# Performance work log

Hardware: AMD Instinct MI355X
Metric: run time of the kernel (lower is better)

## Reference

```python
"""Hybrid diffusion / flow-matching backbone layer over latent tokens with a context prefix.

Each layer: adaLN-modulated RMSNorm -> one combined input projection whose columns are split
into two parallel head groups (differential attention | grouped-query attention with q/k RMSNorm),
both with 2-D axial rotary positions on latent tokens, concatenated into one output projection;
then adaLN-modulated RMSNorm -> product-key single-neuron expert retrieval (PEER) channel mixer.
Context tokens share all layer weights, are modulated by the learned constant c_ctx, and read only
context keys; latent queries read all context keys plus all latent keys in one softmax.

Inputs:  x (BATCH, SEQ, D_MODEL), c (BATCH, D_MODEL), ctx (BATCH, CTX_LEN, D_MODEL), c_ctx (D_MODEL,)
Output:  (BATCH, SEQ, D_MODEL) final-RMSNorm latent stream.
"""
import math
import jax, jax.numpy as jnp
from jax import lax

D_MODEL = 1024
BATCH = 8
SEQ = 4096
DEPTH = 1

GRID_W = 64
CTX_LEN = 256
HEAD_DIM = 64
ROPE_THETA = 10000.0
NORM_EPS = 1e-6
Q_BLOCK = 128
DIFF_HEADS = 4
DIFF_V_DIM = 2 * HEAD_DIM
DIFF_WIDTH = DIFF_HEADS * DIFF_V_DIM
GQA_Q_HEADS = 8
GQA_KV_HEADS = 2
GQA_GROUP = GQA_Q_HEADS // GQA_KV_HEADS
GQA_WIDTH = GQA_Q_HEADS * HEAD_DIM
MIX_WIDTH = DIFF_WIDTH + GQA_WIDTH
GQA_KV_WIDTH = GQA_KV_HEADS * HEAD_DIM
IN_COLS = 3 * DIFF_WIDTH + GQA_WIDTH + 2 * GQA_KV_WIDTH
_IN_SPLITS = (DIFF_WIDTH, 2 * DIFF_WIDTH, 3 * DIFF_WIDTH,
              3 * DIFF_WIDTH + GQA_WIDTH, 3 * DIFF_WIDTH + GQA_WIDTH + GQA_KV_WIDTH)
PEER_HEADS = 8
PEER_N_KEYS = 128
PEER_N_EXPERTS = PEER_N_KEYS * PEER_N_KEYS
PEER_QUERY_DIM = 256
PEER_HALF = PEER_QUERY_DIM // 2
PEER_TOPK = 16
PEER_CHUNK = 128


def rmsnorm(x, g):
    xf = x.astype(jnp.float32)
    y = xf * lax.rsqrt(jnp.mean(xf * xf, axis=-1, keepdims=True) + NORM_EPS)
    return (y * g.astype(jnp.float32)).astype(x.dtype)


def modulate(h, shift, scale):
    return h * (1 + scale) + shift


def _rope_axis(x, pos):
    d = x.shape[-1]
    half = d // 2
    freqs = ROPE_THETA ** (-jnp.arange(half, dtype=jnp.float32) / half)
    ang = pos.astype(jnp.float32)[:, None] * freqs[None, :]
    shape = (1, x.shape[1]) + (1,) * (x.ndim - 3) + (half,)
    cos = jnp.cos(ang).reshape(shape).astype(x.dtype)
    sin = jnp.sin(ang).reshape(shape).astype(x.dtype)
    x1, x2 = x[..., :half], x[..., half:]
    return jnp.concatenate([x1 * cos - x2 * sin, x1 * sin + x2 * cos], axis=-1)


def rope2d(x):
    n = x.shape[1]
    rows = n // GRID_W
    row_pos = jnp.broadcast_to(jnp.arange(rows, dtype=jnp.int32)[:, None], (rows, GRID_W)).reshape(-1)
    col_pos = jnp.broadcast_to(jnp.arange(GRID_W, dtype=jnp.int32)[None, :], (rows, GRID_W)).reshape(-1)
    d = x.shape[-1] // 2
    return jnp.concatenate([_rope_axis(x[..., :d], row_pos), _rope_axis(x[..., d:], col_pos)], axis=-1)


def attend(q, k, v):
    """Bidirectional softmax attention swept in Q_BLOCK-query blocks.
    q (B, S, Hkv, G, d), k (B, L, Hkv, d), v (B, L, Hkv, dv) -> (B, S, Hkv, G, dv)."""
    B, S, Hk, G, d = q.shape
    nb = S // Q_BLOCK
    qb = q.reshape(B, nb, Q_BLOCK, Hk, G, d).swapaxes(0, 1)
    scale = d ** -0.5

    def one(qblk):
        s = jnp.einsum('bqhgd,bkhd->bhgqk', qblk, k, preferred_element_type=jnp.float32) * scale
        p = jax.nn.softmax(s, axis=-1).astype(v.dtype)
        return jnp.einsum('bhgqk,bkhe->bqhge', p, v)

    o = lax.map(one, qb)
    return o.swapaxes(0, 1).reshape(B, S, Hk, G, v.shape[-1])


def _mixer_heads(p):
    B, S, _ = p.shape
    dq, dk, dv, gq, gk, gv = jnp.split(p, _IN_SPLITS, axis=-1)
    return (dq.reshape(B, S, DIFF_HEADS, 2, HEAD_DIM),
            dk.reshape(B, S, DIFF_HEADS, 2, HEAD_DIM),
            dv.reshape(B, S, DIFF_HEADS, DIFF_V_DIM),
            gq.reshape(B, S, GQA_Q_HEADS, HEAD_DIM),
            gk.reshape(B, S, GQA_KV_HEADS, HEAD_DIM),
            gv.reshape(B, S, GQA_KV_HEADS, HEAD_DIM))


def _mix_queries(dq, gq, dk, dv, gk, gv, lam, lambda_init, subln_g, w_out):
    B, S = dq.shape[:2]
    o1 = attend(dq[:, :, :, 0, None, :], dk[:, :, :, 0, :], dv)
    o2 = attend(dq[:, :, :, 1, None, :], dk[:, :, :, 1, :], dv)
    od = (o1 - lam.astype(o1.dtype) * o2)[:, :, :, 0, :]
    od = rmsnorm(od, subln_g) * (1.0 - lambda_init)
    og = attend(gq.reshape(B, S, GQA_KV_HEADS, GQA_GROUP, HEAD_DIM), gk, gv)
    o = jnp.concatenate([od.reshape(B, S, DIFF_WIDTH), og.reshape(B, S, GQA_WIDTH)], axis=-1)
    return o @ w_out


def peer(h, w_q, subkeys, u, v):
    """Product-key retrieval of single-neuron experts. h (B, S, D) -> (B, S, D)."""
    B, S, D = h.shape
    xs = h.reshape(-1, PEER_CHUNK, D)

    def one(xc):
        C = xc.shape[0]
        q = (xc @ w_q).reshape(C, PEER_HEADS, 2, PEER_HALF)
        s = jnp.einsum('chpd,hpnd->chpn', q, subkeys, preferred_element_type=jnp.float32)
        sv, si = lax.top_k(s, PEER_TOPK)
        cand = sv[:, :, 0, :, None] + sv[:, :, 1, None, :]
        cand_id = si[:, :, 0, :, None] * PEER_N_KEYS + si[:, :, 1, None, :]
        best, pos = lax.top_k(cand.reshape(C, PEER_HEADS, PEER_TOPK * PEER_TOPK), PEER_TOPK)
        ids = jnp.take_along_axis(cand_id.reshape(C, PEER_HEADS, PEER_TOPK * PEER_TOPK), pos, axis=-1)
        g = jax.nn.softmax(best, axis=-1)
        ue = jnp.take(u, ids, axis=0)
        ve = jnp.take(v, ids, axis=0)
        a = jax.nn.gelu(jnp.einsum('cd,chkd->chk', xc, ue), approximate=False)
        return jnp.einsum('chk,chkd->cd', (g * a).astype(xc.dtype), ve)

    return lax.map(one, xs).reshape(B, S, D)


def setup_inputs(seed: int = 0) -> dict:
    key = jax.random.key(seed)
    ks = jax.random.split(key, 24)
    D = D_MODEL
    nrm = lambda k, shape, s: jax.random.normal(k, shape, jnp.float32) * s
    return {
        "x": nrm(ks[0], (BATCH, SEQ, D), 1.0),
        "c": nrm(ks[1], (BATCH, D), 1.0),
        "ctx": nrm(ks[2], (BATCH, CTX_LEN, D), 1.0),
        "c_ctx": nrm(ks[3], (D,), 1.0),
        "w_mod": nrm(ks[4], (DEPTH, D, 6 * D), 0.5 * D ** -0.5),
        "b_mod": nrm(ks[5], (DEPTH, 6 * D), 0.01),
        "norm1_g": 1.0 + nrm(ks[6], (DEPTH, D), 0.02),
        "norm2_g": 1.0 + nrm(ks[7], (DEPTH, D), 0.02),
        "w_in": nrm(ks[8], (DEPTH, D, IN_COLS), D ** -0.5),
        "w_out": nrm(ks[9], (DEPTH, MIX_WIDTH, D), MIX_WIDTH ** -0.5),
        "diff_lq1": nrm(ks[10], (DEPTH, HEAD_DIM), 0.1),
        "diff_lk1": nrm(ks[11], (DEPTH, HEAD_DIM), 0.1),
        "diff_lq2": nrm(ks[12], (DEPTH, HEAD_DIM), 0.1),
        "diff_lk2": nrm(ks[13], (DEPTH, HEAD_DIM), 0.1),
        "diff_subln_g": 1.0 + nrm(ks[14], (DEPTH, DIFF_V_DIM), 0.02),
        "gqa_q_norm_g": 1.0 + nrm(ks[15], (DEPTH, HEAD_DIM), 0.02),
        "gqa_k_norm_g": 1.0 + nrm(ks[16], (DEPTH, HEAD_DIM), 0.02),
        "peer_wq": nrm(ks[17], (DEPTH, D, PEER_HEADS * PEER_QUERY_DIM), D ** -0.5),
        "peer_subkeys": nrm(ks[18], (DEPTH, PEER_HEADS, 2, PEER_N_KEYS, PEER_HALF), PEER_HALF ** -0.5),
        "peer_u": nrm(ks[19], (DEPTH, PEER_N_EXPERTS, D), D ** -0.5),
        "peer_v": nrm(ks[20], (DEPTH, PEER_N_EXPERTS, D), (PEER_HEADS * PEER_TOPK) ** -0.5),
        "final_norm_g": 1.0 + nrm(ks[21], (D,), 0.02),
    }


def reference(x, c, ctx, c_ctx, w_mod, b_mod, norm1_g, norm2_g, w_in, w_out,
              diff_lq1, diff_lk1, diff_lq2, diff_lk2, diff_subln_g,
              gqa_q_norm_g, gqa_k_norm_g, peer_wq, peer_subkeys, peer_u, peer_v,
              final_norm_g):
    for i in range(DEPTH):
        last = i == DEPTH - 1
        lambda_init = 0.8 - 0.6 * math.exp(-0.3 * i)
        mod_x = (jax.nn.silu(c) @ w_mod[i] + b_mod[i])[:, None, :]
        mod_c = jax.nn.silu(c_ctx) @ w_mod[i] + b_mod[i]
        sh1x, sc1x, g1x, sh2x, sc2x, g2x = jnp.split(mod_x, 6, axis=-1)
        sh1c, sc1c, g1c, sh2c, sc2c, g2c = jnp.split(mod_c, 6, axis=-1)

        hx = modulate(rmsnorm(x, norm1_g[i]), sh1x, sc1x)
        hc = modulate(rmsnorm(ctx, norm1_g[i]), sh1c, sc1c)
        c_dq, c_dk, c_dv, c_gq, c_gk, c_gv = _mixer_heads(hc @ w_in[i])
        x_dq, x_dk, x_dv, x_gq, x_gk, x_gv = _mixer_heads(hx @ w_in[i])
        c_gq = rmsnorm(c_gq, gqa_q_norm_g[i])
        c_gk = rmsnorm(c_gk, gqa_k_norm_g[i])
        x_gq = rope2d(rmsnorm(x_gq, gqa_q_norm_g[i]))
        x_gk = rope2d(rmsnorm(x_gk, gqa_k_norm_g[i]))
        x_dq = rope2d(x_dq)
        x_dk = rope2d(x_dk)
        lam = (jnp.exp(jnp.sum(diff_lq1[i].astype(jnp.float32) * diff_lk1[i].astype(jnp.float32)))
               - jnp.exp(jnp.sum(diff_lq2[i].astype(jnp.float32) * diff_lk2[i].astype(jnp.float32)))
               + lambda_init)
        out_x = _mix_queries(x_dq, x_gq,
                             jnp.concatenate([c_dk, x_dk], axis=1),
                             jnp.concatenate([c_dv, x_dv], axis=1),
                             jnp.concatenate([c_gk, x_gk], axis=1),
                             jnp.concatenate([c_gv, x_gv], axis=1),
                             lam, lambda_init, diff_subln_g[i], w_out[i])
        if not last:
            out_c = _mix_queries(c_dq, c_gq, c_dk, c_dv, c_gk, c_gv,
                                 lam, lambda_init, diff_subln_g[i], w_out[i])
            ctx = ctx + g1c * out_c
        x = x + g1x * out_x

        hx2 = modulate(rmsnorm(x, norm2_g[i]), sh2x, sc2x)
        x = x + g2x * peer(hx2, peer_wq[i], peer_subkeys[i], peer_u[i], peer_v[i])
        if not last:
            hc2 = modulate(rmsnorm(ctx, norm2_g[i]), sh2c, sc2c)
            ctx = ctx + g2c * peer(hc2, peer_wq[i], peer_subkeys[i], peer_u[i], peer_v[i])
    return rmsnorm(x, final_norm_g)
```

## Files before the change

### kernel.hip

```cpp
#include <hip/hip_runtime.h>
#include <hip/hip_cooperative_groups.h>
#include <cstdio>
namespace cg = cooperative_groups;

typedef __attribute__((ext_vector_type(8))) short bf16x8;
typedef __attribute__((ext_vector_type(16))) float f32x16;
#define DI __device__ __forceinline__
#define MFMA(a, b, c) __builtin_amdgcn_mfma_f32_32x32x16_bf16((a), (b), (c), 0, 0, 0)

#define NB 8
#define SEQ 4096
#define CTX 256
#define LK 4352
#define DM 1024
#define NROWS_ALL 34816
#define NROWS_X 32768
#define INC 2304
#define EPS 1e-6f
#define NT 512
#define NW 8

#define WS_MOD   0ull
#define WS_ROPE  (WS_MOD + 221184ull)
#define WS_LAM   (WS_ROPE + 8192ull)
// ... 139 lines not shown
  const int lrow = tid >> 3, lch = tid & 7;
  uint4 x0, x1, x2, x3, x4, x5, y0, y1, y2, y3, y4, y5;
#pragma unroll
  for (int i = 0; i < 2; ++i)
#pragma unroll
    for (int j = 0; j < 2; ++j)
#pragma unroll
      for (int r = 0; r < 16; ++r) acc[i][j][r] = 0.f;
#define GPTR(R) (((R) * 64 < RA) ? gA + (size_t)(lrow + (R) * 64) * DM + lch * 8 : gB + (size_t)(lrow + (R) * 64 - RA) * DM + lch * 8)
#define G_LOAD(P, K0) { P##0 = *(const uint4*)(GPTR(0) + (K0)); P##1 = *(const uint4*)(GPTR(1) + (K0)); P##2 = *(const uint4*)(GPTR(2) + (K0)); \
                 P##3 = *(const uint4*)(GPTR(3) + (K0)); P##4 = *(const uint4*)(GPTR(4) + (K0)); P##5 = *(const uint4*)(GPTR(5) + (K0)); }
#define G_STORE(P, BUF) { short* d_ = lds + (BUF) * STG + lrow * GLD + lch * 8; \
                 *(uint4*)(d_) = P##0; *(uint4*)(d_ + 64 * GLD) = P##1; *(uint4*)(d_ + 128 * GLD) = P##2; *(uint4*)(d_ + 192 * GLD) = P##3; *(uint4*)(d_ + 256 * GLD) = P##4; *(uint4*)(d_ + 320 * GLD) = P##5; }
#define G_COMPUTE(BUF) { const short* fa = lds + (BUF) * STG + (64 * wa + fr) * GLD + h * 8; const short* fb = lds + (BUF) * STG + (RA + 64 * wb + fr) * GLD + h * 8; \
    _Pragma("unroll") for (int s = 0; s < 4; ++s) { \
      bf16x8 a0 = *(const bf16x8*)(fa + s * 16), a1 = *(const bf16x8*)(fa + 32 * GLD + s * 16); \
      bf16x8 b0 = *(const bf16x8*)(fb + s * 16), b1 = *(const bf16x8*)(fb + 32 * GLD + s * 16); \
      acc[0][0] = MFMA(a0, b0, acc[0][0]); acc[0][1] = MFMA(a0, b1, acc[0][1]); \
      acc[1][0] = MFMA(a1, b0, acc[1][0]); acc[1][1] = MFMA(a1, b1, acc[1][1]); } }
  G_LOAD(x, 0)
  G_STORE(x, 0)
  __syncthreads();
  const int fr = lane & 31, h = lane >> 5;
  G_LOAD(x, 64)
  G_LOAD(y, 128)
  for (int kt = 0; kt < 16; kt += 2) {
    G_COMPUTE(0)
    G_STORE(x, 1)
    __syncthreads();
    { const int k0 = (kt + 3 < 16 ? kt + 3 : 15) * 64; G_LOAD(x, k0) }
    G_COMPUTE(1)
    G_STORE(y, 0)
    __syncthreads();
    { const int k0 = (kt + 4 < 16 ? kt + 4 : 15) * 64; G_LOAD(y, k0) }
  }
#undef GPTR
#undef G_LOAD
#undef G_STORE
#undef G_COMPUTE
}

#define P0_MOD 192
#define P0_TR  1344
#define P0_CV  (32 + 8192)
#define P0_ITEMS (P0_MOD + P0_TR + P0_CV + 1)
DI float silu(float v) { return v / (1.f + __expf(-v)); }

DI void phase0(const Params& p, float* ldsf) {
  const int tid = threadIdx.x & 255, sb = threadIdx.x >> 8;
  ldsf += sb * 11520;
  for (int it0 = 2 * blockIdx.x; it0 < P0_ITEMS; it0 += 2 * gridDim.x) {
    const int it = it0 + sb;
    if (it >= P0_ITEMS) continue;
    if (it < P0_MOD) {
      for (int e = tid; e < 9 * 1024; e += 256) { float v = e < 8192 ? p.c[e] : p.c_ctx[e - 8192]; ldsf[e] = silu(v); }
      __syncthreads();
      const int col = tid & 31, kg = tid >> 5, n = it * 32 + col;
      float a[9];
#pragma unroll
      for (int r = 0; r < 9; ++r) a[r] = 0.f;
      for (int k = kg * 128; k < kg * 128 + 128; k += 16) {
        float w[16];
#pragma unroll
        for (int u = 0; u < 16; ++u) w[u] = p.w_mod[(size_t)(k + u) * 6144 + n];
#pragma unroll
        for (int u = 0; u < 16; ++u)
#pragma unroll
          for (int r = 0; r < 9; ++r) a[r] += ldsf[r * 1024 + k + u] * w[u];
      }
      float* red = ldsf + 9216;
#pragma unroll
      for (int r = 0; r < 9; ++r) red[(kg * 9 + r) * 32 + col] = a[r];
      __syncthreads();
      for (int idx = tid; idx < 288; idx += 256) {
        const int r = idx >> 5, cc = idx & 31; float s = 0.f;
#pragma unroll
        for (int g = 0; g < 8; ++g) s += red[(g * 9 + r) * 32 + cc];
        ((float*)(p.ws + WS_MOD))[r * 6144 + it * 32 + cc] = s + p.b_mod[it * 32 + cc];
      }
      __syncthreads();
    } else if (it < P0_MOD + P0_TR) {
      int t = it - P0_MOD; const float* src; unsigned short* dst; int N, nt_cnt;
      if (t < 576) { src = p.w_in; dst = (unsigned short*)(p.ws + WS_WIN); N = 2304; nt_cnt = 36; }
      else if (t < 832) { t -= 576; src = p.w_out; dst = (unsigned short*)(p.ws + WS_WOUT); N = 1024; nt_cnt = 16; }
      else { t -= 832; src = p.wq; dst = (unsigned short*)(p.ws + WS_WQ); N = 2048; nt_cnt = 32; }
      const int kt = t / nt_cnt, nt = t % nt_cnt;
      const int cc = tid & 63, r0 = tid >> 6;
#pragma unroll
      for (int j = 0; j < 16; ++j) { int r = r0 + 4 * j; ldsf[r * 65 + cc] = src[(size_t)(kt * 64 + r) * N + nt * 64 + cc]; }
      __syncthreads();
#pragma unroll
      for (int j = 0; j < 16; ++j) { int n = r0 + 4 * j; dst[(size_t)(nt * 64 + n) * 1024 + kt * 64 + cc] = (unsigned short)f2bf(ldsf[cc * 65 + n]); }
      __syncthreads();
    } else if (it < P0_MOD + P0_TR + 32) {
      const int t = it - P0_MOD - P0_TR; const float* src = p.sk; char* dst = p.ws + WS_SK;
#pragma unroll
      for (int j = 0; j < 4; ++j) {
        size_t idx = (size_t)t * 8192 + j * 2048 + tid * 8;
        float4 a = *(const float4*)(src + idx), b = *(const float4*)(src + idx + 4);
        uint4 o; o.x = pack2(a.x, a.y); o.y = pack2(a.z, a.w); o.z = pack2(b.x, b.y); o.w = pack2(b.z, b.w);
        *(uint4*)(dst + idx * 2) = o;
      }
    } else if (it < P0_MOD + P0_TR + P0_CV) {
      int t = it - P0_MOD - P0_TR - 32;
      const bool isv = t >= 4096; t &= 4095;
      const float* src = isv ? p.v : p.u;
      char* dst = p.ws + (isv ? WS_V : WS_U);
      float* sc = (float*)(p.ws + (isv ? WS_SV : WS_SU));
      const int lane = tid & 63, row = t * 4 + (tid >> 6);
      const float4* s4 = (const float4*)(src + (size_t)row * 1024);
      float4 q[4]; float am = 0.f;
#pragma unroll
      for (int j = 0; j < 4; ++j) { q[j] = s4[lane + 64 * j]; am = fmaxf(am, fmaxf(fmaxf(fabsf(q[j].x), fabsf(q[j].y)), fmaxf(fabsf(q[j].z), fabsf(q[j].w)))); }
#pragma unroll
      for (int o = 32; o > 0; o >>= 1) am = fmaxf(am, __shfl_xor(am, o));
      const float scl = am > 0.f ? 384.f / am : 1.f;
      uint4 o;
      unsigned* ow = (unsigned*)&o;
#pragma unroll
      for (int j = 0; j < 4; ++j) {
        int w = 0;
        w = __builtin_amdgcn_cvt_pk_fp8_f32(q[j].x * scl, q[j].y * scl, w, false);
        w = __builtin_amdgcn_cvt_pk_fp8_f32(q[j].z * scl, q[j].w * scl, w, true);
        ow[j] = (unsigned)w;
      }
#pragma unroll
      for (int j = 0; j < 4; ++j) ((unsigned*)(dst + (size_t)row * 1024))[lane + 64 * j] = ow[j];
      if (lane == 0) sc[row] = am > 0.f ? am / 384.f : 1.f;
    } else {
      float2* rt = (float2*)(p.ws + WS_ROPE);
      for (int e = tid; e < 1024; e += 256) {
        const int pos = e >> 4, fi = e & 15;
        float freq = powf(10000.f, -(float)fi / 16.f);
        float ang = (float)pos * freq;
        rt[e] = make_float2(cosf(ang), sinf(ang));
      }
      if (tid == 0) {
        float s1 = 0.f, s2 = 0.f;
        for (int i = 0; i < 64; ++i) { s1 += p.lq1[i] * p.lk1[i]; s2 += p.lq2[i] * p.lk2[i]; }
        *(float*)(p.ws + WS_LAM) = expf(s1) - expf(s2) + 0.2f;
      }
    }
  }
}

DI void prep_row(const float* __restrict__ src, const float* __restrict__ g, const float* __restrict__ sh, const float* __restrict__ sc, short* __restrict__ dst) {
  const int lane = threadIdx.x & 63;
  float4 v[4]; float ss = 0.f;
#pragma unroll
  for (int j = 0; j < 4; ++j) { v[j] = *(const float4*)(src + 4 * (lane + 64 * j)); ss += v[j].x * v[j].x + v[j].y * v[j].y + v[j].z * v[j].z + v[j].w * v[j].w; }
  ss = wave_sum(ss);
  const float rinv = rsqrtf(ss * (1.f / 1024.f) + EPS);
#pragma unroll
  for (int j = 0; j < 4; ++j) {
    const int d = 4 * (lane + 64 * j);
    float4 gg = *(const float4*)(g + d), s1 = *(const float4*)(sc + d), s0 = *(const float4*)(sh + d);
    float y0 = v[j].x * rinv * gg.x * (1.f + s1.x) + s0.x;
    float y1 = v[j].y * rinv * gg.y * (1.f + s1.y) + s0.y;
    float y2 = v[j].z * rinv * gg.z * (1.f + s1.z) + s0.z;
    float y3 = v[j].w * rinv * gg.w * (1.f + s1.w) + s0.w;
    uint2 o; o.x = pack2(y0, y1); o.y = pack2(y2, y3);
    *(uint2*)(dst + d) = o;
  }
}
DI void phase1(const Params& p) {
  const int wave = threadIdx.x >> 6;
  const float* mod = (const float*)(p.ws + WS_MOD);
  for (int g = blockIdx.x; g < NROWS_ALL / NW; g += gridDim.x) {
    const int r = g * NW + wave, b = r / LK, t = r % LK;
    const float* src = t < CTX ? p.ctx + ((size_t)b * CTX + t) * DM : p.x + ((size_t)b * SEQ + t - CTX) * DM;
    const float* m = mod + (t < CTX ? 8 : b) * 6144;
    prep_row(src, p.n1g, m, m + 1024, (short*)(p.ws + WS_HN) + (size_t)r * DM);
  }
}
DI void phase5(const Params& p) {
  const int wave = threadIdx.x >> 6;
  const float* mod = (const float*)(p.ws + WS_MOD);
  for (int g = blockIdx.x; g < NROWS_X / NW; g += gridDim.x) {
    const int r = g * NW + wave, b = r / SEQ;
    const float* m = mod + b * 6144;
    prep_row(p.out + (size_t)r * DM, p.n2g, m + 3072, m + 4096, (short*)(p.ws + WS_HN) + (size_t)r * DM);
  }
}

DI void phase2(const Params& p, short* lds) {
  const int tid = threadIdx.x, lane = tid & 63, wave = tid >> 6, fr = lane & 31, h = lane >> 5;
  const short* HN = (const short*)(p.ws + WS_HN);
  const short* WIN = (const short*)(p.ws + WS_WIN);
  const float2* rope = (const float2*)(p.ws + WS_ROPE);
  const int xcd = blockIdx.x & 7, slot = blockIdx.x >> 3, nslots = gridDim.x >> 3;
  for (int lt = slot; lt < 17 * 18; lt += nslots) {
    const int ct = lt % 18, rt = xcd + 8 * (lt / 18);
    const int b = rt / 17, trow = (rt % 17) * 256;
    const bool isctx = trow < CTX;
    const bool qtype = (ct < 4) || (ct >= 12 && ct < 16);
    if (isctx && qtype) continue;
    const bool vtype = (ct >= 8 && ct < 12) || ct == 17;
    f32x16 acc[2][2];
    const short* gTok = HN + (size_t)rt * 256 * DM;
    const short* gW = WIN + (size_t)ct * 128 * DM;
    if (vtype) {
      const int wa = wave >> 1, wb = wave & 1;
      gemm_ml8<4, 2>(gTok, gW, lds, acc);
#pragma unroll
      for (int tb = 0; tb < 2; ++tb)
#pragma unroll
        for (int ta = 0; ta < 2; ++ta)
#pragma unroll
          for (int A = 0; A < 2; ++A) {
            const f32x16& c = acc[ta][tb];
            *(bf16x8*)(lds + (64 * wb + 32 * tb + fr) * 264 + 64 * wa + 32 * ta + 16 * A + 8 * h) =
                pack8(c[8 * A], c[8 * A + 1], c[8 * A + 2], c[8 * A + 3], c[8 * A + 4], c[8 * A + 5], c[8 * A + 6], c[8 * A + 7]);
          }
      __syncthreads();
      {
        const int c32 = tid & 31;
#pragma unroll
        for (int it = 0; it < 8; ++it) {
          const int f = (tid >> 5) + 16 * it;
          short* rowp;
          if (ct == 17) rowp = (short*)(p.ws + WS_VGT) + ((size_t)(b * 2 + (f >> 6)) * 64 + (f & 63)) * LK;
          else rowp = (short*)(p.ws + WS_VDT) + ((size_t)(b * 4 + (ct - 8)) * 128 + f) * LK;
          *(uint4*)(rowp + trow + c32 * 8) = *(const uint4*)(lds + f * 264 + c32 * 8);
        }
      }
      __syncthreads();
    } else {
      const int wa = wave >> 2, wb = wave & 3;
      gemm_ml8<2, 4>(gW, gTok, lds, acc);
      const bool norm = ct >= 12;
      const float* gn = (ct == 16) ? p.gkn : p.gqn;
#pragma unroll
      for (int tb = 0; tb < 2; ++tb) {
        const int t = trow + 64 * wb + 32 * tb + fr;
        const int s = t - CTX;
        float v[2][16];
#pragma unroll
        for (int ta = 0; ta < 2; ++ta)
#pragma unroll
          for (int i = 0; i < 16; ++i) v[ta][i] = acc[ta][tb][i];
        if (norm) {
          float ss = 0.f;
#pragma unroll
          for (int ta = 0; ta < 2; ++ta)
#pragma unroll
            for (int i = 0; i < 16; ++i) ss += v[ta][i] * v[ta][i];
          ss += __shfl_xor(ss, 32);
          const float rinv = rsqrtf(ss * (1.f / 64.f) + EPS);
#pragma unroll
          for (int ta = 0; ta < 2; ++ta)
#pragma unroll
            for (int i = 0; i < 16; ++i) v[ta][i] *= rinv * gn[32 * ta + crow(i, h)];
        }
        if (!isctx) {
          const int pr = s >> 6, pc = s & 63;
#pragma unroll
          for (int ta = 0; ta < 2; ++ta) {
            const int pos = ta ? pc : pr;
#pragma unroll
            for (int i = 0; i < 8; ++i) {
              const float2 cs = rope[pos * 16 + crow(i, h)];
              const float x1 = v[ta][i], x2 = v[ta][i + 8];
              v[ta][i] = x1 * cs.x - x2 * cs.y;
              v[ta][i + 8] = x1 * cs.y + x2 * cs.x;
            }
          }
        }
        short* srow = lds + (64 * wb + 32 * tb + fr) * 136 + 64 * wa;
#pragma unroll
        for (int ta = 0; ta < 2; ++ta)
#pragma unroll
          for (int g = 0; g < 4; ++g) {
            uint2 o; o.x = pack2(v[ta][4 * g], v[ta][4 * g + 1]); o.y = pack2(v[ta][4 * g + 2], v[ta][4 * g + 3]);
            *(uint2*)(srow + 32 * ta + 8 * g + 4 * h) = o;
          }
      }
      __syncthreads();
      {
        const int c8 = tid & 7;
#pragma unroll
        for (int it = 0; it < 8; ++it) {
          const int rowid = (tid >> 3) + 64 * it, tl = rowid & 255, hsel = rowid >> 8;
          const int t = trow + tl, s = t - CTX;
          short* dst;
          if (ct < 4)       dst = (short*)(p.ws + WS_QD) + ((size_t)(b * 8 + ct * 2 + hsel) * SEQ + s) * 64;
          else if (ct < 8)  dst = (short*)(p.ws + WS_KD) + ((size_t)(b * 8 + (ct - 4) * 2 + hsel) * LK + t) * 64;
          else if (ct < 16) dst = (short*)(p.ws + WS_QG) + ((size_t)(b * 8 + (ct - 12) * 2 + hsel) * SEQ + s) * 64;
          else              dst = (short*)(p.ws + WS_KG) + ((size_t)(b * 2 + hsel) * LK + t) * 64;
          *(uint4*)(dst + c8 * 8) = *(const uint4*)(lds + tl * 136 + hsel * 64 + c8 * 8);
        }
      }
      __syncthreads();
    }
  }
}

DI float xhalf_max(float v) { float a = v, b = v; asm volatile("s_nop 1\n\tv_permlane32_swap_b32 %0, %1\n\ts_nop 1" : "+v"(a), "+v"(b)); return fmaxf(a, b); }
#define ALD 72
#define SM_C 0.18033688011112042f
#define SM_THR 8.0f
template <int DV>
DI void attn_run(const short* __restrict__ Qp, const short* __restrict__ Kp, const short* __restrict__ Vtp, short* lds, f32x16 (&O)[DV / 32]) {
  constexpr int NDV = DV / 32;
  constexpr int BUFSZ = (64 + 128) * ALD;
  const int tid = threadIdx.x, lane = tid & 63, wave = tid >> 6, fr = lane & 31, h = lane >> 5;
  bf16x8 qf[4];
#pragma unroll
  for (int s = 0; s < 4; ++s) qf[s] = *(const bf16x8*)(Qp + (size_t)(wave * 32 + fr) * 64 + s * 16 + h * 8);
#pragma unroll
  for (int d = 0; d < NDV; ++d)
#pragma unroll
    for (int i = 0; i < 16; ++i) O[d][i] = 0.f;
  float m = -1e30f, lsum = 0.f;
  const int lrow = tid >> 3, lch = tid & 7;
  uint4 kr0, vr0, vr1 = make_uint4(0, 0, 0, 0);
  const short* pK = Kp + (size_t)lrow * 64 + lch * 8;
  const short* pV = Vtp + (size_t)lrow * LK + lch * 8;
#define A_LOAD(K0) { kr0 = *(const uint4*)(pK + (size_t)(K0) * 64); vr0 = *(const uint4*)(pV + (K0)); \
                 if (NDV == 4) { vr1 = *(const uint4*)(pV + (size_t)64 * LK + (K0)); } }
#define A_STORE(DK) { short* dk_ = (DK) + lrow * ALD + lch * 8; short* dv_ = dk_ + 64 * ALD; \
                 *(uint4*)(dk_) = kr0; *(uint4*)(dv_) = vr0; if (NDV == 4) { *(uint4*)(dv_ + 64 * ALD) = vr1; } }
  A_LOAD(0)
  A_STORE(lds)
  __syncthreads();
  A_LOAD(64)
  for (int kt = 0; kt < 68; ++kt) {
    const int buf = kt & 1;
    const short* sK = lds + buf * BUFSZ;
    const short* sV = sK + 64 * ALD;
    f32x16 S[2];
    {
      bf16x8 kf[2][4];
#pragma unroll
      for (int j = 0; j < 2; ++j)
#pragma unroll
        for (int s = 0; s < 4; ++s) kf[j][s] = *(const bf16x8*)(sK + (32 * j + fr) * ALD + s * 16 + h * 8);
#pragma unroll
      for (int j = 0; j < 2; ++j)
#pragma unroll
        for (int i = 0; i < 16; ++i) S[j][i] = 0.f;
#pragma unroll
      for (int s = 0; s < 4; ++s)
#pragma unroll
        for (int j = 0; j < 2; ++j) S[j] = MFMA(kf[j][s], qf[s], S[j]);
    }
    float mx = S[0][0];
#pragma unroll
    for (int i = 1; i < 16; ++i) mx = fmaxf(mx, S[0][i]);
#pragma unroll
    for (int i = 0; i < 16; ++i) mx = fmaxf(mx, S[1][i]);
    mx = xhalf_max(mx);
    const float mc = mx * SM_C;
    if (__any(mc > m + SM_THR)) {
      const float mn = fmaxf(m, mc);
      const float alpha = __builtin_amdgcn_exp2f(m - mn);
      m = mn; lsum *= alpha;
#pragma unroll
      for (int d = 0; d < NDV; ++d)
#pragma unroll
        for (int i = 0; i < 16; ++i) O[d][i] *= alpha;
    }
#pragma unroll
    for (int j = 0; j < 2; ++j)
#pragma unroll
      for (int i = 0; i < 16; ++i) { float pv = __builtin_amdgcn_exp2f(S[j][i] * SM_C - m); S[j][i] = pv; lsum += pv; }
    bf16x8 pf[2][2];
#pragma unroll
    for (int j = 0; j < 2; ++j)
#pragma unroll
      for (int s = 0; s < 2; ++s)
        pf[j][s] = pack8(S[j][8 * s], S[j][8 * s + 1], S[j][8 * s + 2], S[j][8 * s + 3], S[j][8 * s + 4], S[j][8 * s + 5], S[j][8 * s + 6], S[j][8 * s + 7]);
#pragma unroll
    for (int dh = 0; dh < NDV / 2; ++dh) {
      bf16x8 vf[2][2][2];
#pragma unroll
      for (int dd = 0; dd < 2; ++dd)
#pragma unroll
        for (int j = 0; j < 2; ++j)
#pragma unroll
          for (int s = 0; s < 2; ++s) vf[dd][j][s] = *(const bf16x8*)(sV + (32 * (2 * dh + dd) + fr) * ALD + 32 * j + 16 * s + 8 * h);
#pragma unroll
      for (int j = 0; j < 2; ++j)
#pragma unroll
        for (int s = 0; s < 2; ++s)
#pragma unroll
          for (int dd = 0; dd < 2; ++dd) O[2 * dh + dd] = MFMA(vf[dd][j][s], pf[j][s], O[2 * dh + dd]);
    }
    A_STORE(lds + (buf ^ 1) * BUFSZ)
    __syncthreads();
    const int k0n = (kt < 66 ? kt + 2 : 67) * 64;
    A_LOAD(k0n)
  }
#undef A_LOAD
#undef A_STORE
  lsum += __shfl_xor(lsum, 32);
  const float inv = 1.f / lsum;
#pragma unroll
  for (int d = 0; d < NDV; ++d)
#pragma unroll
    for (int i = 0; i < 16; ++i) O[d][i] *= inv;
}

DI void attn_diff_item(const Params& p, short* lds, int b, int hd, int qb) {
  const int lane = threadIdx.x & 63, wave = threadIdx.x >> 6, fr = lane & 31, h = lane >> 5;
  const short* Vt = (const short*)(p.ws + WS_VDT) + (size_t)(b * 4 + hd) * 128 * LK;
  short* rowp = (short*)(p.ws + WS_OMIX) + ((size_t)b * SEQ + qb * 256 + wave * 32 + fr) * DM + hd * 128;
  {
    f32x16 O[4];
    attn_run<128>((const short*)(p.ws + WS_QD) + ((size_t)(b * 8 + hd * 2) * SEQ + qb * 256) * 64,
                  (const short*)(p.ws + WS_KD) + (size_t)(b * 8 + hd * 2) * LK * 64, Vt, lds, O);
#pragma unroll
    for (int d = 0; d < 4; ++d)
#pragma unroll
      for (int g = 0; g < 4; ++g) {
        uint2 o; o.x = pack2(O[d][4 * g], O[d][4 * g + 1]); o.y = pack2(O[d][4 * g + 2], O[d][4 * g + 3]);
        *(uint2*)(rowp + 32 * d + 8 * g + 4 * h) = o;
      }
  }
  f32x16 O[4];
  attn_run<128>((const short*)(p.ws + WS_QD) + ((size_t)(b * 8 + hd * 2 + 1) * SEQ + qb * 256) * 64,
                (const short*)(p.ws + WS_KD) + (size_t)(b * 8 + hd * 2 + 1) * LK * 64, Vt, lds, O);
  const float lam = *(const float*)(p.ws + WS_LAM);
  float ss = 0.f;
#pragma unroll
  for (int d = 0; d < 4; ++d)
#pragma unroll
    for (int g = 0; g < 4; ++g) {
      const uint2 o1 = *(const uint2*)(rowp + 32 * d + 8 * g + 4 * h);
      float a0 = bflo(o1.x) - lam * O[d][4 * g], a1 = bfhi(o1.x) - lam * O[d][4 * g + 1];
      float a2 = bflo(o1.y) - lam * O[d][4 * g + 2], a3 = bfhi(o1.y) - lam * O[d][4 * g + 3];
      O[d][4 * g] = a0; O[d][4 * g + 1] = a1; O[d][4 * g + 2] = a2; O[d][4 * g + 3] = a3;
      ss += a0 * a0 + a1 * a1 + a2 * a2 + a3 * a3;
    }
  ss += __shfl_xor(ss, 32);
  const float rinv = rsqrtf(ss * (1.f / 128.f) + EPS) * 0.8f;
#pragma unroll
  for (int d = 0; d < 4; ++d)
#pragma unroll
    for (int g = 0; g < 4; ++g) {
      const int dv = 32 * d + 8 * g + 4 * h;
      const float4 sg = *(const float4*)(p.subln + dv);
      uint2 o; o.x = pack2(O[d][4 * g] * rinv * sg.x, O[d][4 * g + 1] * rinv * sg.y);
      o.y = pack2(O[d][4 * g + 2] * rinv * sg.z, O[d][4 * g + 3] * rinv * sg.w);
      *(uint2*)(rowp + dv) = o;
    }
}
DI void attn_gqa2_item(const Params& p, short* lds, int b, int kvh, int pair, int qb) {
  constexpr int BUFSZ = (64 + 128) * ALD;
  const int tid = threadIdx.x, lane = tid & 63, wave = tid >> 6, fr = lane & 31, h = lane >> 5;
  const int qh0 = kvh * 4 + pair * 2;
  const short* Qp0 = (const short*)(p.ws + WS_QG) + ((size_t)(b * 8 + qh0) * SEQ + qb * 256) * 64;
  const short* Qp1 = Qp0 + (size_t)SEQ * 64;
  const short* Kp = (const short*)(p.ws + WS_KG) + (size_t)(b * 2 + kvh) * LK * 64;
  const short* Vtp = (const short*)(p.ws + WS_VGT) + (size_t)(b * 2 + kvh) * 64 * LK;
  bf16x8 qf[2][4];
#pragma unroll
  for (int s = 0; s < 4; ++s) {
    qf[0][s] = *(const bf16x8*)(Qp0 + (size_t)(wave * 32 + fr) * 64 + s * 16 + h * 8);
    qf[1][s] = *(const bf16x8*)(Qp1 + (size_t)(wave * 32 + fr) * 64 + s * 16 + h * 8);
  }
  f32x16 O[2][2];
#pragma unroll
  for (int a = 0; a < 2; ++a)
#pragma unroll
    for (int d = 0; d < 2; ++d)
#pragma unroll
      for (int i = 0; i < 16; ++i) O[a][d][i] = 0.f;
  float m[2] = {-1e30f, -1e30f}, lsum[2] = {0.f, 0.f};
  const int lrow = tid >> 3, lch = tid & 7;
  uint4 kr0, vr0;
  const short* pK = Kp + (size_t)lrow * 64 + lch * 8;
  const short* pV = Vtp + (size_t)lrow * LK + lch * 8;
#define A_LOAD(K0) { kr0 = *(const uint4*)(pK + (size_t)(K0) * 64); vr0 = *(const uint4*)(pV + (K0)); }
#define A_STORE(DK) { short* dk_ = (DK) + lrow * ALD + lch * 8; short* dv_ = dk_ + 64 * ALD; *(uint4*)(dk_) = kr0; *(uint4*)(dv_) = vr0; }
  A_LOAD(0)
  A_STORE(lds)
  __syncthreads();
  A_LOAD(64)
  for (int kt = 0; kt < 68; ++kt) {
    const int buf = kt & 1;
    const short* sK = lds + buf * BUFSZ;
    const short* sV = sK + 64 * ALD;
    f32x16 S[2][2];
    {
      bf16x8 kf[2][4];
#pragma unroll
      for (int j = 0; j < 2; ++j)
#pragma unroll
        for (int s = 0; s < 4; ++s) kf[j][s] = *(const bf16x8*)(sK + (32 * j + fr) * ALD + s * 16 + h * 8);
#pragma unroll
      for (int a = 0; a < 2; ++a)
#pragma unroll
        for (int j = 0; j < 2; ++j)
#pragma unroll
          for (int i = 0; i < 16; ++i) S[a][j][i] = 0.f;
#pragma unroll
      for (int s = 0; s < 4; ++s)
#pragma unroll
        for (int j = 0; j < 2; ++j)
#pragma unroll
          for (int a = 0; a < 2; ++a) S[a][j] = MFMA(kf[j][s], qf[a][s], S[a][j]);
    }
    bf16x8 pf[2][2][2];
#pragma unroll
    for (int a = 0; a < 2; ++a) {
      float mx = S[a][0][0];
#pragma unroll
      for (int i = 1; i < 16; ++i) mx = fmaxf(mx, S[a][0][i]);
#pragma unroll
      for (int i = 0; i < 16; ++i) mx = fmaxf(mx, S[a][1][i]);
      mx = xhalf_max(mx);
      const float mc = mx * SM_C;
      if (__any(mc > m[a] + SM_THR)) {
        const float mn = fmaxf(m[a], mc);
        const float alpha = __builtin_amdgcn_exp2f(m[a] - mn);
        m[a] = mn; lsum[a] *= alpha;
#pragma unroll
        for (int d = 0; d < 2; ++d)
#pragma unroll
          for (int i = 0; i < 16; ++i) O[a][d][i] *= alpha;
      }
#pragma unroll
      for (int j = 0; j < 2; ++j)
#pragma unroll
        for (int i = 0; i < 16; ++i) { float pv = __builtin_amdgcn_exp2f(S[a][j][i] * SM_C - m[a]); S[a][j][i] = pv; lsum[a] += pv; }
#pragma unroll
      for (int j = 0; j < 2; ++j)
#pragma unroll
        for (int s = 0; s < 2; ++s)
          pf[a][j][s] = pack8(S[a][j][8 * s], S[a][j][8 * s + 1], S[a][j][8 * s + 2], S[a][j][8 * s + 3], S[a][j][8 * s + 4], S[a][j][8 * s + 5], S[a][j][8 * s + 6], S[a][j][8 * s + 7]);
    }
    {
      bf16x8 vf[2][2][2];
#pragma unroll
      for (int d = 0; d < 2; ++d)
#pragma unroll
        for (int j = 0; j < 2; ++j)
#pragma unroll
          for (int s = 0; s < 2; ++s) vf[d][j][s] = *(const bf16x8*)(sV + (32 * d + fr) * ALD + 32 * j + 16 * s + 8 * h);
#pragma unroll
      for (int j = 0; j < 2; ++j)
#pragma unroll
        for (int s = 0; s < 2; ++s)
#pragma unroll
          for (int d = 0; d < 2; ++d)
#pragma unroll
            for (int a = 0; a < 2; ++a) O[a][d] = MFMA(vf[d][j][s], pf[a][j][s], O[a][d]);
    }
    A_STORE(lds + (buf ^ 1) * BUFSZ)
    __syncthreads();
    const int k0n = (kt < 66 ? kt + 2 : 67) * 64;
    A_LOAD(k0n)
  }
#undef A_LOAD
#undef A_STORE
#pragma unroll
  for (int a = 0; a < 2; ++a) {
    float l = lsum[a]; l += __shfl_xor(l, 32);
    const float inv = 1.f / l;
    short* rowp = (short*)(p.ws + WS_OMIX) + ((size_t)b * SEQ + qb * 256 + wave * 32 + fr) * DM + 512 + (qh0 + a) * 64;
#pragma unroll
    for (int d = 0; d < 2; ++d)
#pragma unroll
      for (int g = 0; g < 4; ++g) {
        uint2 o; o.x = pack2(O[a][d][4 * g] * inv, O[a][d][4 * g + 1] * inv); o.y = pack2(O[a][d][4 * g + 2] * inv, O[a][d][4 * g + 3] * inv);
        *(uint2*)(rowp + 32 * d + 8 * g + 4 * h) = o;
      }
  }
}
DI void phase3(const Params& p, short* lds) {
  const int xcd = blockIdx.x & 7, slot = blockIdx.x >> 3, nslots = gridDim.x >> 3;
  for (int j = slot; j < 64; j += nslots) {
    const int grp = xcd * 4 + (j >> 4);
    attn_diff_item(p, lds, grp >> 2, grp & 3, j & 15);
  }
  for (int j = slot; j < 64; j += nslots) {
    const int sg = xcd * 2 + (j >> 5);
    attn_gqa2_item(p, lds, sg >> 1, sg & 1, (j & 31) >> 4, j & 15);
  }
}

DI void phase4(const Params& p, short* lds) {
  const int tid = threadIdx.x, lane = tid & 63, wave = tid >> 6, wa = wave >> 1, wb = wave & 1, fr = lane & 31, h = lane >> 5;
  const float* mod = (const float*)(p.ws + WS_MOD);
  float* stg = (float*)lds;
  const int xcd = blockIdx.x & 7, slot = blockIdx.x >> 3, nslots = gridDim.x >> 3;
  for (int lt = slot; lt < 16 * 8; lt += nslots) {
    const int ct = lt & 7, rt = xcd + 8 * (lt >> 3);
    f32x16 acc[2][2];
    gemm_ml8<4, 2>((const short*)(p.ws + WS_OMIX) + (size_t)rt * 256 * DM, (const short*)(p.ws + WS_WOUT) + (size_t)ct * 128 * DM, lds, acc);
    const int b = rt >> 4;
#pragma unroll
    for (int tb = 0; tb < 2; ++tb)
#pragma unroll
      for (int ta = 0; ta < 2; ++ta)
#pragma unroll
        for (int i = 0; i < 16; ++i) stg[(64 * wa + 32 * ta + crow(i, h)) * 132 + 64 * wb + 32 * tb + fr] = acc[ta][tb][i];
    __syncthreads();
    const int n4 = (tid & 31) * 4, r0 = tid >> 5;
    const float4 g1 = *(const float4*)(mod + b * 6144 + 2048 + ct * 128 + n4);
#pragma unroll 4
    for (int it = 0; it < 16; ++it) {
      const int r = r0 + 16 * it;
      const size_t gi = ((size_t)rt * 256 + r) * DM + ct * 128 + n4;
      const float4 a = *(const float4*)(stg + r * 132 + n4), xv = *(const float4*)(p.x + gi);
      *(float4*)(p.out + gi) = make_float4(xv.x + g1.x * a.x, xv.y + g1.y * a.y, xv.z + g1.z * a.z, xv.w + g1.w * a.w);
    }
    __syncthreads();
  }
}

DI void cex(int& a, int& b, bool desc) { int mx = max(a, b), mn = min(a, b); a = desc ? mx : mn; b = desc ? mn : mx; }
DI void merge16(int (&a)[16], bool desc) {
#pragma unroll
  for (int j = 8; j > 0; j >>= 1)
#pragma unroll
    for (int i = 0; i < 16; ++i) { const int l = i ^ j; if (l > i) cex(a[i], a[l], desc); }
}
#define QLD 136
DI void phase6(const Params& p, short* lds) {
  const int tid = threadIdx.x, lane = tid & 63, wave = tid >> 6, wa = wave >> 2, wb = wave & 3, fr = lane & 31, h = lane >> 5;
  short* sQ = lds; short* sK = lds + 256 * QLD;
  int* TK1 = (int*)(p.ws + WS_QD);
  const int xcd = blockIdx.x & 7, slot = blockIdx.x >> 3, nslots = gridDim.x >> 3;
  for (int lt = slot; lt < 16 * 16; lt += nslots) {
    const int hp = lt & 15, rt = xcd + 8 * (lt >> 4);
    {
      f32x16 acc[2][2];
      gemm_ml8<2, 4>((const short*)(p.ws + WS_WQ) + (size_t)hp * 128 * DM, (const short*)(p.ws + WS_HN) + (size_t)rt * 256 * DM, lds, acc);
#pragma unroll
      for (int tb = 0; tb < 2; ++tb)
#pragma unroll
        for (int ta = 0; ta < 2; ++ta)
#pragma unroll
          for (int g = 0; g < 4; ++g) {
            const f32x16& c = acc[ta][tb];
            uint2 o; o.x = pack2(c[4 * g], c[4 * g + 1]); o.y = pack2(c[4 * g + 2], c[4 * g + 3]);
            *(uint2*)(sQ + (64 * wb + 32 * tb + fr) * QLD + 64 * wa + 32 * ta + 8 * g + 4 * h) = o;
          }
    }
    {
      const short* skg = (const short*)(p.ws + WS_SK) + (size_t)hp * 128 * 128;
#pragma unroll
      for (int r = 0; r < 4; ++r) { const int c = tid + 512 * r; *(uint4*)(sK + (c >> 4) * QLD + (c & 15) * 8) = *(const uint4*)(skg + c * 8); }
    }
    __syncthreads();
    int v[64];
    {
      f32x16 sc[4];
#pragma unroll
      for (int k = 0; k < 4; ++k)
#pragma unroll
        for (int i = 0; i < 16; ++i) sc[k][i] = 0.f;
#pragma unroll
      for (int ks = 0; ks < 8; ++ks) {
        bf16x8 qf = *(const bf16x8*)(sQ + (32 * wave + fr) * QLD + ks * 16 + 8 * h);
#pragma unroll
        for (int k = 0; k < 4; ++k) {
          bf16x8 kf = *(const bf16x8*)(sK + (32 * k + fr) * QLD + ks * 16 + 8 * h);
          sc[k] = MFMA(kf, qf, sc[k]);
        }
      }
#pragma unroll
      for (int k = 0; k < 4; ++k)
#pragma unroll
        for (int i = 0; i < 16; ++i) {
          int key = __float_as_int(sc[k][i]); key ^= (key >> 31) & 0x7fffffff;
          v[16 * k + i] = (key & ~127) | (127 - (32 * k + crow(i, h)));
        }
    }
#pragma unroll
    for (int k = 2; k <= 16; k <<= 1)
#pragma unroll
      for (int j = k >> 1; j > 0; j >>= 1)
#pragma unroll
        for (int i = 0; i < 64; ++i) { const int l = i ^ j; if (l > i) cex(v[i], v[l], (i & k) != 0); }
    int a[16], bb[16];
#pragma unroll
    for (int i = 0; i < 16; ++i) { a[i] = max(v[i], v[16 + i]); bb[i] = max(v[32 + i], v[48 + i]); }
    merge16(a, false); merge16(bb, true);
#pragma unroll
    for (int i = 0; i < 16; ++i) a[i] = max(a[i], bb[i]);
    merge16(a, true);
#pragma unroll
    for (int i = 0; i < 16; ++i) bb[i] = __shfl_xor(a[i], 32);
#pragma unroll
    for (int i = 0; i < 16; ++i) a[i] = max(a[i], bb[15 - i]);
    merge16(a, true);
    {
      int* dst = TK1 + ((size_t)rt * 256 + 32 * wave + fr) * 256 + hp * 16 + 8 * h;
      int4 o0, o1;
      o0.x = h ? a[8] : a[0]; o0.y = h ? a[9] : a[1]; o0.z = h ? a[10] : a[2]; o0.w = h ? a[11] : a[3];
      o1.x = h ? a[12] : a[4]; o1.y = h ? a[13] : a[5]; o1.z = h ? a[14] : a[6]; o1.w = h ? a[15] : a[7];
      *(int4*)dst = o0; *(int4*)(dst + 4) = o1;
    }
    __syncthreads();
  }
// ... 365 lines not shown
```

Measured before the change: 2.520 ms.

## Software-pipeline attention so next tile's QK^T overlaps current softmax and PV

Restructures the attention inner loop so the QK^T MFMAs for tile kt+1 are issued before the softmax and PV work of tile kt. K and V now use separate double-buffered LDS slots, and K is prefetched one tile further ahead than V. The loop is unrolled by two with ping-pong score registers. The aim is to hide exp/max latency behind matrix work. In exchange it raises register pressure, and it now always loads and stores the second V half even when DV=64, which adds memory traffic and reads beyond that head's V rows.

Result: faster. 2.459 ms (-2.4%).

```diff
diff --git a/kernel.hip b/kernel.hip
--- a/kernel.hip
+++ b/kernel.hip
@@ -465,7 +465,6 @@
 template <int DV>
 DI void attn_run(const short* __restrict__ Qp, const short* __restrict__ Kp, const short* __restrict__ Vtp, short* lds, f32x16 (&O)[DV / 32]) {
   constexpr int NDV = DV / 32;
-  constexpr int BUFSZ = (64 + 128) * ALD;
   const int tid = threadIdx.x, lane = tid & 63, wave = tid >> 6, fr = lane & 31, h = lane >> 5;
   bf16x8 qf[4];
 #pragma unroll
@@ -476,42 +475,34 @@
     for (int i = 0; i < 16; ++i) O[d][i] = 0.f;
   float m = -1e30f, lsum = 0.f;
   const int lrow = tid >> 3, lch = tid & 7;
-  uint4 kr0, vr0, vr1 = make_uint4(0, 0, 0, 0);
+  uint4 kr0, vr0, vr1;
   const short* pK = Kp + (size_t)lrow * 64 + lch * 8;
   const short* pV = Vtp + (size_t)lrow * LK + lch * 8;
-#define A_LOAD(K0) { kr0 = *(const uint4*)(pK + (size_t)(K0) * 64); vr0 = *(const uint4*)(pV + (K0)); \
-                 if (NDV == 4) { vr1 = *(const uint4*)(pV + (size_t)64 * LK + (K0)); } }
-#define A_STORE(DK) { short* dk_ = (DK) + lrow * ALD + lch * 8; short* dv_ = dk_ + 64 * ALD; \
-                 *(uint4*)(dk_) = kr0; *(uint4*)(dv_) = vr0; if (NDV == 4) { *(uint4*)(dv_ + 64 * ALD) = vr1; } }
-  A_LOAD(0)
-  A_STORE(lds)
-  __syncthreads();
-  A_LOAD(64)
-  for (int kt = 0; kt < 68; ++kt) {
-    const int buf = kt & 1;
-    const short* sK = lds + buf * BUFSZ;
-    const short* sV = sK + 64 * ALD;
-    f32x16 S[2];
-    {
-      bf16x8 kf[2][4];
-#pragma unroll
-      for (int j = 0; j < 2; ++j)
-#pragma unroll
-        for (int s = 0; s < 4; ++s) kf[j][s] = *(const bf16x8*)(sK + (32 * j + fr) * ALD + s * 16 + h * 8);
-#pragma unroll
-      for (int j = 0; j < 2; ++j)
-#pragma unroll
-        for (int i = 0; i < 16; ++i) S[j][i] = 0.f;
-#pragma unroll
-      for (int s = 0; s < 4; ++s)
-#pragma unroll
-        for (int j = 0; j < 2; ++j) S[j] = MFMA(kf[j][s], qf[s], S[j]);
-    }
-    float mx = S[0][0];
-#pragma unroll
-    for (int i = 1; i < 16; ++i) mx = fmaxf(mx, S[0][i]);
-#pragma unroll
-    for (int i = 0; i < 16; ++i) mx = fmaxf(mx, S[1][i]);
+  short* const ldsV = lds + 2 * 64 * ALD;
+#define K_LOAD(K0) { kr0 = *(const uint4*)(pK + (size_t)(K0) * 64); }
+#define V_LOAD(K0) { vr0 = *(const uint4*)(pV + (K0)); vr1 = *(const uint4*)(pV + (size_t)64 * LK + (K0)); }
+#define K_STORE(SLOT) { *(uint4*)(lds + (SLOT) * 64 * ALD + lrow * ALD + lch * 8) = kr0; }
+#define V_STORE(SLOT) { short* dv_ = ldsV + (SLOT) * 128 * ALD + lrow * ALD + lch * 8; *(uint4*)(dv_) = vr0; *(uint4*)(dv_ + 64 * ALD) = vr1; }
+  auto qk = [&](int slot, f32x16 (&S)[2]) __attribute__((always_inline)) {
+    const short* sK = lds + slot * 64 * ALD;
+#pragma unroll
+    for (int j = 0; j < 2; ++j) {
+      bf16x8 kf[4];
+#pragma unroll
+      for (int s = 0; s < 4; ++s) kf[s] = *(const bf16x8*)(sK + (32 * j + fr) * ALD + s * 16 + h * 8);
+#pragma unroll
+      for (int i = 0; i < 16; ++i) S[j][i] = 0.f;
+#pragma unroll
+      for (int s = 0; s < 4; ++s) S[j] = MFMA(kf[s], qf[s], S[j]);
+    }
+  };
+  auto step = [&](int kt, f32x16 (&Sc)[2], f32x16 (&Sn)[2]) __attribute__((always_inline)) {
+    qk((kt + 1) & 1, Sn);
+    float mx = Sc[0][0];
+#pragma unroll
+    for (int i = 1; i < 16; ++i) mx = fmaxf(mx, Sc[0][i]);
+#pragma unroll
+    for (int i = 0; i < 16; ++i) mx = fmaxf(mx, Sc[1][i]);
     mx = xhalf_max(mx);
     const float mc = mx * SM_C;
     if (__any(mc > m + SM_THR)) {
@@ -526,36 +517,47 @@
 #pragma unroll
     for (int j = 0; j < 2; ++j)
 #pragma unroll
-      for (int i = 0; i < 16; ++i) { float pv = __builtin_amdgcn_exp2f(S[j][i] * SM_C - m); S[j][i] = pv; lsum += pv; }
+      for (int i = 0; i < 16; ++i) { float pv = __builtin_amdgcn_exp2f(Sc[j][i] * SM_C - m); Sc[j][i] = pv; lsum += pv; }
     bf16x8 pf[2][2];
 #pragma unroll
     for (int j = 0; j < 2; ++j)
 #pragma unroll
       for (int s = 0; s < 2; ++s)
-        pf[j][s] = pack8(S[j][8 * s], S[j][8 * s + 1], S[j][8 * s + 2], S[j][8 * s + 3], S[j][8 * s + 4], S[j][8 * s + 5], S[j][8 * s + 6], S[j][8 * s + 7]);
-#pragma unroll
-    for (int dh = 0; dh < NDV / 2; ++dh) {
-      bf16x8 vf[2][2][2];
-#pragma unroll
-      for (int dd = 0; dd < 2; ++dd)
-#pragma unroll
-        for (int j = 0; j < 2; ++j)
-#pragma unroll
-          for (int s = 0; s < 2; ++s) vf[dd][j][s] = *(const bf16x8*)(sV + (32 * (2 * dh + dd) + fr) * ALD + 32 * j + 16 * s + 8 * h);
+        pf[j][s] = pack8(Sc[j][8 * s], Sc[j][8 * s + 1], Sc[j][8 * s + 2], Sc[j][8 * s + 3], Sc[j][8 * s + 4], Sc[j][8 * s + 5], Sc[j][8 * s + 6], Sc[j][8 * s + 7]);
+    const short* sV = ldsV + (kt & 1) * 128 * ALD;
+#pragma unroll
+    for (int d = 0; d < NDV; ++d) {
+      bf16x8 vf[2][2];
 #pragma unroll
       for (int j = 0; j < 2; ++j)
 #pragma unroll
-        for (int s = 0; s < 2; ++s)
-#pragma unroll
-          for (int dd = 0; dd < 2; ++dd) O[2 * dh + dd] = MFMA(vf[dd][j][s], pf[j][s], O[2 * dh + dd]);
-    }
-    A_STORE(lds + (buf ^ 1) * BUFSZ)
+        for (int s = 0; s < 2; ++s) vf[j][s] = *(const bf16x8*)(sV + (32 * d + fr) * ALD + 32 * j + 16 * s + 8 * h);
+#pragma unroll
+      for (int j = 0; j < 2; ++j)
+#pragma unroll
+        for (int s = 0; s < 2; ++s) O[d] = MFMA(vf[j][s], pf[j][s], O[d]);
+    }
+    K_STORE(kt & 1)
+    V_STORE((kt + 1) & 1)
     __syncthreads();
-    const int k0n = (kt < 66 ? kt + 2 : 67) * 64;
-    A_LOAD(k0n)
-  }
-#undef A_LOAD
-#undef A_STORE
+    const int kn = (kt < 65 ? kt + 3 : 67) * 64, vn = (kt < 66 ? kt + 2 : 67) * 64;
+    K_LOAD(kn)
+    V_LOAD(vn)
+  };
+  K_LOAD(0) V_LOAD(0)
+  K_STORE(0) V_STORE(0)
+  K_LOAD(64)
+  K_STORE(1)
+  __syncthreads();
+  f32x16 Sa[2], Sb[2];
+  qk(0, Sa);
+  __syncthreads();
+  K_LOAD(128) V_LOAD(64)
+  for (int kt = 0; kt < 68; kt += 2) { step(kt, Sa, Sb); step(kt + 1, Sb, Sa); }
+#undef K_LOAD
+#undef V_LOAD
+#undef K_STORE
+#undef V_STORE
   lsum += __shfl_xor(lsum, 32);
   const float inv = 1.f / lsum;
 #pragma unroll
```
